# Kernel tuning notes

Measured on AMD Instinct MI355X. Metric: run time of the kernel, lower is better.

## Reference

```python
"""Hybrid interleaved decoder trunk: mLSTM (xLSTM) and RG-LRU (Griffin) token mixers.

Layer i uses token mixer (i mod 2): even layers -> chunkwise-parallel mLSTM matrix memory,
odd layers -> Griffin recurrent block (width-4 causal depthwise conv + RG-LRU, gelu gate branch).
Every layer: pre-RMSNorm -> token mixer -> residual add, pre-RMSNorm -> SwiGLU FFN -> residual add.
A final RMSNorm is applied after the last layer.

Input  x: (BATCH, SEQ, D_MODEL) float32
Output  : (BATCH, SEQ, D_MODEL)
"""
import jax, jax.numpy as jnp
from jax import lax

D_MODEL = 2048
BATCH = 2
SEQ = 8192
DEPTH = 2

N_MIXERS = 2
N_A_LAYERS = (DEPTH + 1) // 2
N_B_LAYERS = DEPTH // 2
EPS = 1e-6

M_HEADS = 8
M_QK_DIM = D_MODEL // 2
M_V_DIM = D_MODEL
M_DK = M_QK_DIM // M_HEADS
M_DV = M_V_DIM // M_HEADS
M_PROJ = 2 * M_QK_DIM + 2 * M_V_DIM + 2 * M_HEADS
M_CHUNK = 64

R_WIDTH = D_MODEL
R_BLOCKS = 8
R_BLOCK_W = R_WIDTH // R_BLOCKS
R_CONV_W = 4
R_C = 8.0

D_FF = ((8 * D_MODEL // 3 + 255) // 256) * 256


def rms_norm(x, g):
    xf = x.astype(jnp.float32)
    y = xf * lax.rsqrt(jnp.mean(xf * xf, axis=-1, keepdims=True) + EPS)
    return (y * g.astype(jnp.float32)).astype(x.dtype)


def swiglu(x, w_in, w_out):
    g, u = jnp.split(x @ w_in, 2, axis=-1)
    return (jax.nn.silu(g) * u) @ w_out


def mlstm_chunkwise(q, k, v, ig, lf):
    """Stabilised mLSTM in chunkwise-parallel form.
    q, k: (B,H,S,DK); v: (B,H,S,DV); ig (input-gate log values), lf (log forget): (B,H,S).
    Returns normalised hidden h_tilde: (B,H,S,DV). State C stored scaled by exp(-m)."""
    B, H, S, DK = q.shape
    DV = v.shape[-1]
    nc = S // M_CHUNK

    def to_chunks(t):
        return jnp.moveaxis(t.reshape(B, H, nc, M_CHUNK, *t.shape[3:]), 2, 0)

    qc, kc, vc, ic, fc = (to_chunks(t) for t in (q, k, v, ig, lf))
    causal = jnp.tril(jnp.ones((M_CHUNK, M_CHUNK), dtype=bool))

    def step(carry, xs):
        C, n, m = carry
        qb, kb, vb, ib, fb = xs
        b = jnp.cumsum(fb, axis=-1)
        dmat = b[..., :, None] - b[..., None, :] + ib[..., None, :]
        dmat = jnp.where(causal, dmat, -jnp.inf)
        m_inter = b + m[..., None]
        m_t = jnp.maximum(m_inter, jnp.max(dmat, axis=-1))
        w = jnp.exp(dmat - m_t[..., None])
        s = jnp.einsum('bhtd,bhsd->bhts', qb, kb) * w
        scale_inter = jnp.exp(m_inter - m_t)
        num = (jnp.einsum('bhts,bhsv->bhtv', s, vb)
               + scale_inter[..., None] * jnp.einsum('bhtd,bhdv->bhtv', qb, C))
        den = jnp.sum(s, axis=-1) + scale_inter * jnp.einsum('bhtd,bhd->bht', qb, n)
        h = num / jnp.maximum(jnp.abs(den), jnp.exp(-m_t))[..., None]
        b_last = b[..., -1]
        g = b_last[..., None] - b + ib
        m_new = jnp.maximum(b_last + m, jnp.max(g, axis=-1))
        wk = jnp.exp(g - m_new[..., None])
        decay = jnp.exp(b_last + m - m_new)
        kw = kb * wk[..., None]
        C_new = decay[..., None, None] * C + jnp.einsum('bhsd,bhsv->bhdv', kw, vb)
        n_new = decay[..., None] * n + jnp.sum(kw, axis=-2)
        return (C_new, n_new, m_new), h

    init = (jnp.zeros((B, H, DK, DV), jnp.float32),
            jnp.zeros((B, H, DK), jnp.float32),
            jnp.zeros((B, H), jnp.float32))
    _, hc = lax.scan(step, init, (qc, kc, vc, ic, fc))
    return jnp.moveaxis(hc, 0, 2).reshape(B, H, S, DV)


def mlstm_mixer(x, w_in, b_if, head_norm, w_out):
    B, S, _ = x.shape
    proj = x @ w_in
    q, k, v, o, if_pre = jnp.split(
        proj, [M_QK_DIM, 2 * M_QK_DIM, 2 * M_QK_DIM + M_V_DIM, 2 * M_QK_DIM + 2 * M_V_DIM], axis=-1)

    def heads(t, d):
        return t.reshape(B, S, M_HEADS, d).transpose(0, 2, 1, 3).astype(jnp.float32)

    qh = heads(q, M_DK)
    kh = heads(k, M_DK) * (M_DK ** -0.5)
    vh = heads(v, M_DV)
    gates = (if_pre + b_if).astype(jnp.float32).reshape(B, S, 2, M_HEADS)
    ig = gates[:, :, 0].transpose(0, 2, 1)
    lf = jax.nn.log_sigmoid(gates[:, :, 1]).transpose(0, 2, 1)
    h = mlstm_chunkwise(qh, kh, vh, ig, lf)
    h = h * lax.rsqrt(jnp.mean(h * h, axis=-1, keepdims=True) + EPS)
    h = h.transpose(0, 2, 1, 3).reshape(B, S, M_V_DIM) * head_norm.astype(jnp.float32)
    h = h * jax.nn.sigmoid(o.astype(jnp.float32))
    return h.astype(x.dtype) @ w_out


def causal_depthwise_conv(x, w, b):
    C = x.shape[-1]
    y = lax.conv_general_dilated(
        x, w[:, None, :].astype(x.dtype), window_strides=(1,),
        padding=[(R_CONV_W - 1, 0)], dimension_numbers=('NWC', 'WIO', 'NWC'),
        feature_group_count=C)
    return y + b


def rglru_mixer(x, w_in, conv_w, conv_b, gate_w, gate_b, a_param, w_out):
    B, S, _ = x.shape
    gate_branch, rec = jnp.split(x @ w_in, 2, axis=-1)
    rec = causal_depthwise_conv(rec, conv_w, conv_b)
    xb = rec.reshape(B, S, R_BLOCKS, R_BLOCK_W)
    gates = jnp.einsum('bsgi,gio->bsgo', xb, gate_w) + gate_b
    r_pre, i_pre = jnp.split(gates.astype(jnp.float32), 2, axis=-1)
    r = jax.nn.sigmoid(r_pre).reshape(B, S, R_WIDTH)
    i = jax.nn.sigmoid(i_pre).reshape(B, S, R_WIDTH)
    log_a = R_C * r * jax.nn.log_sigmoid(a_param.astype(jnp.float32))
    a = jnp.exp(log_a)
    mult = jnp.sqrt(-jnp.expm1(2.0 * log_a))
    u = mult * (i * rec.astype(jnp.float32))

    def combine(left, right):
        a1, b1 = left
        a2, b2 = right
        return a2 * a1, a2 * b1 + b2

    _, h = lax.associative_scan(combine, (a, u), axis=1)
    y = jax.nn.gelu(gate_branch.astype(jnp.float32)) * h
    return y.astype(x.dtype) @ w_out


def setup_inputs(seed: int = 0) -> dict:
    key = jax.random.key(seed)
    ks = jax.random.split(key, 20)
    f32 = jnp.float32

    def nrm(k, shape, scale):
        return jax.random.normal(k, shape, f32) * scale

    x = jax.random.normal(ks[0], (BATCH, SEQ, D_MODEL), f32)
    norm_mix = 1.0 + nrm(ks[1], (DEPTH, D_MODEL), 0.02)
    norm_ffn = 1.0 + nrm(ks[2], (DEPTH, D_MODEL), 0.02)
    norm_final = 1.0 + nrm(ks[3], (D_MODEL,), 0.02)

    m_w_in = nrm(ks[4], (N_A_LAYERS, D_MODEL, M_PROJ), D_MODEL ** -0.5)
    kb1, kb2 = jax.random.split(ks[5])
    m_b_if = jnp.concatenate([nrm(kb1, (N_A_LAYERS, M_HEADS), 0.1),
                              3.0 + nrm(kb2, (N_A_LAYERS, M_HEADS), 0.1)], axis=-1)
    m_head_norm = 1.0 + nrm(ks[6], (N_A_LAYERS, M_V_DIM), 0.02)
    m_w_out = nrm(ks[7], (N_A_LAYERS, M_V_DIM, D_MODEL), M_V_DIM ** -0.5)

    r_w_in = nrm(ks[8], (N_B_LAYERS, D_MODEL, 2 * R_WIDTH), D_MODEL ** -0.5)
    r_conv_w = nrm(ks[9], (N_B_LAYERS, R_CONV_W, R_WIDTH), R_CONV_W ** -0.5)
    r_conv_b = nrm(ks[10], (N_B_LAYERS, R_WIDTH), 0.02)
    r_gate_w = nrm(ks[11], (N_B_LAYERS, R_BLOCKS, R_BLOCK_W, 2 * R_BLOCK_W), R_BLOCK_W ** -0.5)
    r_gate_b = nrm(ks[12], (N_B_LAYERS, R_BLOCKS, 2 * R_BLOCK_W), 0.02)
    a_c = jax.random.uniform(ks[13], (N_B_LAYERS, R_WIDTH), f32, 0.9, 0.999)
    a_base = a_c ** (1.0 / R_C)
    r_a_param = jnp.log(a_base) - jnp.log1p(-a_base)
    r_w_out = nrm(ks[14], (N_B_LAYERS, R_WIDTH, D_MODEL), R_WIDTH ** -0.5)

    ffn_w_in = nrm(ks[15], (DEPTH, D_MODEL, 2 * D_FF), D_MODEL ** -0.5)
    ffn_w_out = nrm(ks[16], (DEPTH, D_FF, D_MODEL), D_FF ** -0.5)

    return {"x": x, "norm_mix": norm_mix, "norm_ffn": norm_ffn, "norm_final": norm_final,
            "m_w_in": m_w_in, "m_b_if": m_b_if, "m_head_norm": m_head_norm, "m_w_out": m_w_out,
            "r_w_in": r_w_in, "r_conv_w": r_conv_w, "r_conv_b": r_conv_b, "r_gate_w": r_gate_w,
            "r_gate_b": r_gate_b, "r_a_param": r_a_param, "r_w_out": r_w_out,
            "ffn_w_in": ffn_w_in, "ffn_w_out": ffn_w_out}


def reference(x, norm_mix, norm_ffn, norm_final, m_w_in, m_b_if, m_head_norm, m_w_out,
              r_w_in, r_conv_w, r_conv_b, r_gate_w, r_gate_b, r_a_param, r_w_out,
              ffn_w_in, ffn_w_out):
    h = x
    for layer in range(DEPTH):
        hn = rms_norm(h, norm_mix[layer])
        j = layer // N_MIXERS
        if layer % N_MIXERS == 0:
            mix = mlstm_mixer(hn, m_w_in[j], m_b_if[j], m_head_norm[j], m_w_out[j])
        else:
            mix = rglru_mixer(hn, r_w_in[j], r_conv_w[j], r_conv_b[j], r_gate_w[j],
                              r_gate_b[j], r_a_param[j], r_w_out[j])
        h = h + mix
        h = h + swiglu(rms_norm(h, norm_ffn[layer]), ffn_w_in[layer], ffn_w_out[layer])
    return rms_norm(h, norm_final)
```

## Files before the change

kernel.hip:

```cpp
#include <hip/hip_runtime.h>
#include <hip/hip_cooperative_groups.h>
#include <cstdio>
namespace cg = cooperative_groups;

namespace pg8 {
#define PG8_LAS __attribute__((address_space(3)))
typedef unsigned short bf16_t;
typedef short bf16x8 __attribute__((ext_vector_type(8)));
typedef float f32x4 __attribute__((ext_vector_type(4)));
typedef unsigned u32x4 __attribute__((ext_vector_type(4)));
constexpr int BM = 256, BK = 64, HALF = 128, HTB = HALF * BK * 2  , STAGE_BYTES = 8 * HTB, NXCD = 8, WGM = 8;

__host__ __device__ __forceinline__ int lds_byte(int r, int c) { const int st = (r >> 4) * 2 + (c >> 5), rr = r & 15, cc = c & 31, ob = rr * 64 + cc * 2; return st * 1024 + (ob ^ (((ob >> 9) & 1) << 5)); }
__host__ __device__ __forceinline__ void stage_rc(int b, int& R, int& C) { const int st = b / 1024, sb = b % 1024, swz = sb ^ (((sb >> 9) & 1) << 5); R = (st >> 1) * 16 + swz / 64; C = (st & 1) * 32 + (swz % 64) / 2; }
__host__ __device__ __forceinline__ int perm32(int rho) { const int n = rho >> 4, i = rho & 15; return 8 * (i >> 2) + 4 * n + (i & 3); }
struct Unit { int pm, pn, aoff; };
struct Gemm { const bf16_t* A; const bf16_t* Bt; int M, N, K, lda, ldb, wave; };
struct StaticOrder {
    int nM, nN, nwg, G, c;
    __host__ __device__ void init(int M, int N, int G_, int c_) { nM = M / BM; nN = N / BM; nwg = nM * nN; G = G_; c = c_; }
    __host__ __device__ bool next(int i, Unit& u) const {
        const long L = (long)i * G + c; if (L >= nwg) return false;
        int wgid = (int)L; { const int q = nwg / NXCD, r = nwg % NXCD, xcd = wgid % NXCD, off = wgid / NXCD; wgid = (xcd < r ? xcd * (q + 1) : r * (q + 1) + (xcd - r) * q) + off; }
        const int nig = WGM * nN, gid = wgid / nig, fm = gid * WGM, gsz = (nM - fm) < WGM ? (nM - fm) : WGM;
// ... 428 lines not shown
    float* IG = (float*)(a.ws + WS_IG); float* LF = (float*)(a.ws + WS_LF);
#pragma unroll
    for (int rr = 0; rr < 4; ++rr) { const int row = 4 * quad + rr; const float srow = shi(ss, row); const float rs = rsqrtf(srow * (1.0f / 2048.0f) + RMS_EPS);
        const float pre = acc[rr] * rs + bias; const int grow = row0 + row, b = grow >> 13, t = grow & 8191, h = n & 7; const size_t idx = (size_t)(b * 8 + h) * S_ + t;
        if (n < 8) IG[idx] = pre; else LF[idx] = logsigmoidf_(pre); }
}
__device__ __forceinline__ bool cvt_decode(KA a, int r, CvtJob& j) {
    constexpr int I0 = 32 * 192, I1 = 32 * 64, I2 = 32 * 352, I4 = 88 * 64, I6 = 32 * 128, I7 = 8 * 64, I8 = 32 * 64;
    j.gk = nullptr; j.mode = 0; j.K = 2048; j.ldn = 2048; j.N = 2048;
    if (r < I0) { j.W = a.in[I_MWIN]; j.ldn = 6160; j.N = 6144; j.WT = (bf16_t*)(a.ws + WS_WM_IN); j.mode = 1; j.gk = a.in[I_NMIX]; j.item = r; return true; } r -= I0;
    if (r < I1) { j.W = a.in[I_MWOUT]; j.WT = (bf16_t*)(a.ws + WS_WM_OUT); j.item = r; return true; } r -= I1;
    if (r < I2) { j.W = a.in[I_FWIN]; j.ldn = 11264; j.N = 11264; j.WT = (bf16_t*)(a.ws + WS_WF_IN0); j.mode = 2; j.gk = a.in[I_NFFN]; j.item = r; return true; } r -= I2;
    if (r < I2) { j.W = a.in[I_FWIN] + (size_t)2048 * 11264; j.ldn = 11264; j.N = 11264; j.WT = (bf16_t*)(a.ws + WS_WF_IN1); j.mode = 2; j.gk = a.in[I_NFFN] + 2048; j.item = r; return true; } r -= I2;
    if (r < I4) { j.W = a.in[I_FWOUT]; j.K = 5632; j.WT = (bf16_t*)(a.ws + WS_WF_OUT0); j.item = r; return true; } r -= I4;
    if (r < I4) { j.W = a.in[I_FWOUT] + (size_t)5632 * 2048; j.K = 5632; j.WT = (bf16_t*)(a.ws + WS_WF_OUT1); j.item = r; return true; } r -= I4;
    if (r < I6) { j.W = a.in[I_RWIN]; j.ldn = 4096; j.N = 4096; j.WT = (bf16_t*)(a.ws + WS_WR_IN); j.gk = a.in[I_NMIX] + 2048; j.item = r; return true; } r -= I6;
    if (r < I7) { const int blk = r >> 6; j.W = a.in[I_RGW] + (size_t)blk * 256 * 512; j.K = 256; j.ldn = 512; j.N = 512; j.WT = (bf16_t*)(a.ws + WS_WG) + (size_t)blk * 512 * 256; j.mode = 3; j.item = r & 63; return true; } r -= I7;
    if (r < I8) { j.W = a.in[I_RWOUT]; j.WT = (bf16_t*)(a.ws + WS_WR_OUT); j.item = r; return true; }
    return false;
}
__device__ __forceinline__ void prologue(KA a, LAS unsigned char* lds, int bid, int G, int lane, int wave) {
    LAS float* scr = (LAS float*)(lds + wave * 16384);
    for (int g0 = bid * 4; g0 < M_ / 16; g0 += G * 4) {
        const int grp = g0 + (wave & 3); f32x4 acc; float ss;
        x_half(a, grp, wave >> 2, lane, acc, ss);
        LAS float* xs = (LAS float*)(lds + (wave & 3) * 16384 + 12288) + lane * 5;
        if (wave >= 4) { xs[0] = acc[0]; xs[1] = acc[1]; xs[2] = acc[2]; xs[3] = acc[3]; xs[4] = ss; }
        __syncthreads();
        if (wave < 4) { acc[0] += xs[0]; acc[1] += xs[1]; acc[2] += xs[2]; acc[3] += xs[3]; ss += xs[4]; x_finish(a, grp, lane, acc, ss); }
        __syncthreads();
    }
    const int gw = wave * G + bid, NGW = G * 8;
    CvtJob j0, j1; CvtRegs r0, r1;
    int it = gw; bool ok0 = cvt_decode(a, it, j0), ok1;
    if (ok0) cvt_load(j0, r0, lane);
    while (ok0) {
        ok1 = cvt_decode(a, it + NGW, j1); if (ok1) cvt_load(j1, r1, lane);
        cvt_store(j0, r0, scr, lane);
        if (!ok1) break;
        it += 2 * NGW; ok0 = cvt_decode(a, it, j0); if (ok0) cvt_load(j0, r0, lane);
        cvt_store(j1, r1, scr, lane);
    }
}

__device__ __forceinline__ s16x4 tr16(const LAS short* p) { return __builtin_amdgcn_ds_read_tr16_b64_v4i16((LAS s16x4*)p); }
__device__ __forceinline__ bf16x8 tr_frag(const LAS short* T, int pitch, int krow0, int col0, int lane) {
    const int g = lane >> 4, q = (lane & 15) >> 2, p = lane & 3;
    const LAS short* a0 = T + (krow0 + 8 * g + q) * pitch + col0 + 4 * p;
    const s16x4 lo = tr16(a0), hi = tr16(a0 + 4 * pitch);
    bf16x8 r; r[0] = lo[0]; r[1] = lo[1]; r[2] = lo[2]; r[3] = lo[3]; r[4] = hi[0]; r[5] = hi[1]; r[6] = hi[2]; r[7] = hi[3]; return r;
}
constexpr int PQ = 136, PV = 264, PP = 72;
constexpr int L_Q = 0, L_K = 17408, L_KW = 34816, L_V = 52224, L_P = 86016, L_F = 95232;
constexpr int F_B = 0, F_PM = 64, F_SI = 128, F_HD = 192, F_N = 256, F_SSQ = 384;

struct ChunkGates { float a, pm, b, wk, decay, m_new, b_last; };
struct GateScan { float a, b, cm, b_last, cm_last; };
__device__ __forceinline__ GateScan gate_scan(float ig, float lf, int lane) {
    GateScan g; float b = lf;
#pragma unroll
    for (int o = 1; o < 64; o <<= 1) { const float t = shi(b, lane >= o ? lane - o : lane); if (lane >= o) b += t; }
    const float av = ig - b; float cm = av;
#pragma unroll
    for (int o = 1; o < 64; o <<= 1) { const float t = shi(cm, lane >= o ? lane - o : lane); if (lane >= o) cm = fmaxf(cm, t); }
    g.a = av; g.b = b; g.cm = cm; g.b_last = shi(b, 63); g.cm_last = shi(cm, 63); return g;
}
__device__ __forceinline__ ChunkGates gate_finish(const GateScan& s, float m) {
    ChunkGates g; g.a = s.a; g.b = s.b; g.pm = fmaxf(m, s.cm); g.b_last = s.b_last;
    const float pml = fmaxf(m, s.cm_last);
    g.wk = __expf(s.a - pml); g.decay = __expf(m - pml); g.m_new = s.b_last + pml; return g;
}
__device__ __forceinline__ u32x4 scale_bf16x8(u32x4 v, float w) {
    u32x4 o; o.x = cvt_pk_bf16(bf_lo(v.x) * w, bf_hi(v.x) * w); o.y = cvt_pk_bf16(bf_lo(v.y) * w, bf_hi(v.y) * w); o.z = cvt_pk_bf16(bf_lo(v.z) * w, bf_hi(v.z) * w); o.w = cvt_pk_bf16(bf_lo(v.w) * w, bf_hi(v.w) * w); return o;
}
__device__ __forceinline__ void state_update(f32x4 (&C)[8][2], const bf16x8 (&Vf)[2][2], const LAS short* KWs, float decay, int lane) {
#pragma unroll
    for (int db = 0; db < 8; ++db) {
#pragma unroll
        for (int vb = 0; vb < 2; ++vb) C[db][vb] = C[db][vb] * decay;
#pragma unroll
        for (int ks = 0; ks < 2; ++ks) { const bf16x8 A = tr_frag(KWs, PQ, 32 * ks, 16 * db, lane);
#pragma unroll
            for (int vb = 0; vb < 2; ++vb) C[db][vb] = __builtin_amdgcn_mfma_f32_16x16x32_bf16(A, Vf[vb][ks], C[db][vb], 0, 0, 0); } }
}
__device__ __forceinline__ void mlstm_local(KA a, LAS unsigned char* lds, int tid, int lane, int wave) {
    LAS short* KWs = (LAS short*)(lds + L_KW); LAS short* Vs = (LAS short*)(lds + L_V); LAS float* fv = (LAS float*)(lds + L_F);
    const bf16_t* Kg = (const bf16_t*)(a.ws + WS_R0 + 32 * MiB); const bf16_t* Vg = (const bf16_t*)(a.ws + WS_R1);
    const float* IG = (const float*)(a.ws + WS_IG); const float* LF = (const float*)(a.ws + WS_LF);
    for (int item = blockIdx.x; item < 256; item += gridDim.x) {
        const int bh = item >> 4, sc = item & 15, b = bh >> 3, h = bh & 7;
        f32x4 C[8][2];
#pragma unroll
        for (int db = 0; db < 8; ++db) { C[db][0] = (f32x4){0.f, 0.f, 0.f, 0.f}; C[db][1] = (f32x4){0.f, 0.f, 0.f, 0.f}; }
        float m = -1e30f, btot = 0.f;
        __syncthreads();
        if (tid < 128) fv[F_N + tid] = 0.f;
        u32x4 kreg[2], vreg[4]; float igr, lfr;
        { const size_t row0 = (size_t)b * S_ + sc * 512;
#pragma unroll
          for (int i = 0; i < 2; ++i) { const int p = tid + 512 * i, r = p >> 4, pc = p & 15; kreg[i] = *(const u32x4*)(Kg + (row0 + r) * 1024 + h * 128 + pc * 8); }
#pragma unroll
          for (int i = 0; i < 4; ++i) { const int p = tid + 512 * i, r = p >> 5, pc = p & 31; vreg[i] = *(const u32x4*)(Vg + (row0 + r) * 2048 + h * 256 + pc * 8); }
          igr = IG[(size_t)bh * S_ + sc * 512 + lane]; lfr = LF[(size_t)bh * S_ + sc * 512 + lane]; }
        GateScan gs = gate_scan(igr, lfr, lane);
        for (int ch = 0; ch < 8; ++ch) {
            const ChunkGates g = gate_finish(gs, m);
            __syncthreads();
#pragma unroll
            for (int i = 0; i < 2; ++i) { const int p = tid + 512 * i, r = p >> 4, pc = p & 15; *(LAS u32x4*)(KWs + r * PQ + pc * 8) = scale_bf16x8(kreg[i], shi(g.wk, r)); }
#pragma unroll
            for (int i = 0; i < 4; ++i) { const int p = tid + 512 * i, r = p >> 5, pc = p & 31; *(LAS u32x4*)(Vs + r * PV + pc * 8) = vreg[i]; }
            if (ch < 7) { const int t1 = sc * 512 + (ch + 1) * 64; const size_t row1 = (size_t)b * S_ + t1;
#pragma unroll
                for (int i = 0; i < 2; ++i) { const int p = tid + 512 * i, r = p >> 4, pc = p & 15; kreg[i] = *(const u32x4*)(Kg + (row1 + r) * 1024 + h * 128 + pc * 8); }
#pragma unroll
                for (int i = 0; i < 4; ++i) { const int p = tid + 512 * i, r = p >> 5, pc = p & 31; vreg[i] = *(const u32x4*)(Vg + (row1 + r) * 2048 + h * 256 + pc * 8); }
                igr = IG[(size_t)bh * S_ + t1 + lane]; lfr = LF[(size_t)bh * S_ + t1 + lane]; }
            __syncthreads();
            bf16x8 Vf[2][2];
#pragma unroll
            for (int vb = 0; vb < 2; ++vb)
#pragma unroll
                for (int ks = 0; ks < 2; ++ks) Vf[vb][ks] = tr_frag(Vs, PV, 32 * ks, 32 * wave + 16 * vb, lane);
            state_update(C, Vf, KWs, g.decay, lane);
            if (tid < 128) { float s = 0.f;
#pragma unroll 8
                for (int s_ = 0; s_ < 64; ++s_) s += bf2f((unsigned short)KWs[s_ * PQ + tid]);
                fv[F_N + tid] = g.decay * fv[F_N + tid] + s; }
            m = g.m_new; btot += g.b_last;
            if (ch < 7) gs = gate_scan(igr, lfr, lane);
        }
        float* CL = (float*)(a.ws + WS_CL) + (size_t)item * 32768;
#pragma unroll
        for (int db = 0; db < 8; ++db)
#pragma unroll
            for (int vb = 0; vb < 2; ++vb)
#pragma unroll
                for (int r = 0; r < 4; ++r) CL[((db * 2 + vb) * 4 + r) * 512 + tid] = C[db][vb][r];
        if (tid < 128) ((float*)(a.ws + WS_NL))[item * 128 + tid] = fv[F_N + tid];
        if (tid == 0) { ((float*)(a.ws + WS_ML))[item] = m; ((float*)(a.ws + WS_BT))[item] = btot; }
    }
}
__device__ __forceinline__ void mlstm_scan(KA a, LAS unsigned char* lds, int tid, int gtid, int nthr) {
    float* CL = (float*)(a.ws + WS_CL); float* NL = (float*)(a.ws + WS_NL);
    const float* ML = (const float*)(a.ws + WS_ML); const float* BT = (const float*)(a.ws + WS_BT); float* MS = (float*)(a.ws + WS_MS);
    LAS float* fdc = (LAS float*)lds; LAS float* fdl = fdc + 256;
    __syncthreads();
    if (tid < 16) { float m = 0.f, mlv[16], btv[16];
#pragma unroll
        for (int j = 0; j < 16; ++j) { mlv[j] = ML[tid * 16 + j]; btv[j] = BT[tid * 16 + j]; }
#pragma unroll
        for (int j = 0; j < 16; ++j) { const int item = tid * 16 + j; if (gtid < 16) MS[item] = m;
            const float mn = fmaxf(btv[j] + m, mlv[j]); fdc[item] = __expf(btv[j] + m - mn); fdl[item] = __expf(mlv[j] - mn); m = mn; } }
    __syncthreads();
    for (int e = gtid; e < 16 * 32896; e += nthr) { const int bh = e / 32896, idx = e - bh * 32896; float c = 0.f;
        float* p0 = idx < 32768 ? CL + (size_t)(bh * 16) * 32768 + idx : NL + (bh * 16) * 128 + (idx - 32768); const size_t pstep = idx < 32768 ? 32768 : 128;
        float loc[16];
#pragma unroll
        for (int j = 0; j < 16; ++j) loc[j] = p0[j * pstep];
#pragma unroll
        for (int j = 0; j < 16; ++j) { p0[j * pstep] = c; c = fdc[bh * 16 + j] * c + fdl[bh * 16 + j] * loc[j]; } }
}
__device__ __forceinline__ void mlstm_out(KA a, LAS unsigned char* lds, int tid, int lane_in, int wave) {
    LAS short* Qs = (LAS short*)(lds + L_Q); LAS short* Ks = (LAS short*)(lds + L_K); LAS short* KWs = (LAS short*)(lds + L_KW); LAS short* Vs = (LAS short*)(lds + L_V);
    LAS short* Ps = (LAS short*)(lds + L_P); LAS float* fv = (LAS float*)(lds + L_F);
    const bf16_t* Qg = (const bf16_t*)(a.ws + WS_R0); const bf16_t* Kg = (const bf16_t*)(a.ws + WS_R0 + 32 * MiB); const bf16_t* Vg = (const bf16_t*)(a.ws + WS_R1);
    const bf16_t* Og = (const bf16_t*)(a.ws + WS_R2); bf16_t* HG = (bf16_t*)(a.ws + WS_R3);
    const float* IG = (const float*)(a.ws + WS_IG); const float* LF = (const float*)(a.ws + WS_LF); const float* hnorm = a.in[I_MHN];
    for (int item = blockIdx.x; item < 256; item += gridDim.x) {
        const int bh = item >> 4, sc = item & 15, b = bh >> 3, h = bh & 7;
        f32x4 C[8][2];
        { const float* CL = (const float*)(a.ws + WS_CL) + (size_t)item * 32768;
#pragma unroll
          for (int db = 0; db < 8; ++db)
#pragma unroll
            for (int vb = 0; vb < 2; ++vb)
#pragma unroll
                for (int r = 0; r < 4; ++r) C[db][vb][r] = CL[((db * 2 + vb) * 4 + r) * 512 + tid]; }
        float m = ((const float*)(a.ws + WS_MS))[item];
        __syncthreads();
        if (tid < 128) fv[F_N + tid] = ((const float*)(a.ws + WS_NL))[item * 128 + tid];
        u32x4 qreg[2], kreg[2], vreg[4]; float igr, lfr;
        { const int lane = lane_in, tid = wave * 64 + lane; const size_t row0 = (size_t)b * S_ + sc * 512;
#pragma unroll
          for (int i = 0; i < 2; ++i) { const int p = tid + 512 * i, r = p >> 4, pc = p & 15; qreg[i] = *(const u32x4*)(Qg + (row0 + r) * 1024 + h * 128 + pc * 8); kreg[i] = *(const u32x4*)(Kg + (row0 + r) * 1024 + h * 128 + pc * 8); }
#pragma unroll
          for (int i = 0; i < 4; ++i) { const int p = tid + 512 * i, r = p >> 5, pc = p & 31; vreg[i] = *(const u32x4*)(Vg + (row0 + r) * 2048 + h * 256 + pc * 8); }
          igr = IG[(size_t)bh * S_ + sc * 512 + lane]; lfr = LF[(size_t)bh * S_ + sc * 512 + lane]; }
        GateScan gs = gate_scan(igr, lfr, lane_in);
        f32x4 hnr[2];
#pragma unroll
        for (int vb = 0; vb < 2; ++vb) hnr[vb] = *(const f32x4*)(hnorm + h * 256 + 32 * wave + 16 * vb + 4 * (lane_in >> 4));
        for (int ch = 0; ch < 8; ++ch) {
            const int lane = launder_v(lane_in), tid = wave * 64 + lane, l15 = lane & 15, g4 = lane >> 4;
            const int t0 = sc * 512 + ch * 64; const size_t row0 = (size_t)b * S_ + t0;
            const ChunkGates g = gate_finish(gs, m);
            const float si = __expf(m - g.pm);
            if (wave == 0) { fv[F_B + lane] = g.b; fv[F_PM + lane] = g.pm; fv[F_SI + lane] = si; }
#pragma unroll
            for (int i = 0; i < 2; ++i) { const int p = tid + 512 * i, r = p >> 4, pc = p & 15;
                *(LAS u32x4*)(Qs + r * PQ + pc * 8) = qreg[i]; *(LAS u32x4*)(Ks + r * PQ + pc * 8) = kreg[i]; *(LAS u32x4*)(KWs + r * PQ + pc * 8) = scale_bf16x8(kreg[i], shi(g.wk, r)); }
#pragma unroll
            for (int i = 0; i < 4; ++i) { const int p = tid + 512 * i, r = p >> 5, pc = p & 31; *(LAS u32x4*)(Vs + r * PV + pc * 8) = vreg[i]; }
            if (ch < 7) { const size_t row1 = row0 + 64;
#pragma unroll
                for (int i = 0; i < 2; ++i) { const int p = tid + 512 * i, r = p >> 4, pc = p & 15; qreg[i] = *(const u32x4*)(Qg + (row1 + r) * 1024 + h * 128 + pc * 8); kreg[i] = *(const u32x4*)(Kg + (row1 + r) * 1024 + h * 128 + pc * 8); }
#pragma unroll
                for (int i = 0; i < 4; ++i) { const int p = tid + 512 * i, r = p >> 5, pc = p & 31; vreg[i] = *(const u32x4*)(Vg + (row1 + r) * 2048 + h * 256 + pc * 8); }
                igr = IG[(size_t)bh * S_ + t0 + 64 + lane]; lfr = LF[(size_t)bh * S_ + t0 + 64 + lane]; }
            __syncthreads();
            { const int tb = wave >> 1, t = 16 * tb + l15; const float pm_t = shi(g.pm, t);
#pragma unroll
              for (int xx = 0; xx < 2; ++xx) { const int sb = 2 * (wave & 1) + xx; f32x4 sacc = {0.f, 0.f, 0.f, 0.f};
                if (sb <= tb) {
#pragma unroll
                    for (int ks = 0; ks < 4; ++ks) { const bf16x8 A = *(const LAS bf16x8*)(Ks + (16 * sb + l15) * PQ + 32 * ks + 8 * g4), B = *(const LAS bf16x8*)(Qs + t * PQ + 32 * ks + 8 * g4);
                        sacc = __builtin_amdgcn_mfma_f32_16x16x32_bf16(A, B, sacc, 0, 0, 0); } }
                float p[4];
#pragma unroll
                for (int r = 0; r < 4; ++r) { const int s = 16 * sb + 4 * g4 + r; const float a_s = shi(g.a, s); p[r] = (s <= t) ? sacc[r] * __expf(a_s - pm_t) : 0.f; }
                u32x2 w; w.x = cvt_pk_bf16(p[0], p[1]); w.y = cvt_pk_bf16(p[2], p[3]); *(LAS u32x2*)(Ps + t * PP + 16 * sb + 4 * g4) = w; } }
            __syncthreads();
            f32x4 acc[2][4];
#pragma unroll
            for (int vb = 0; vb < 2; ++vb)
#pragma unroll
                for (int tb = 0; tb < 4; ++tb) acc[vb][tb] = (f32x4){0.f, 0.f, 0.f, 0.f};
#pragma unroll
            for (int ks = 0; ks < 4; ++ks) { bf16x8 Cf[2];
#pragma unroll
                for (int vb = 0; vb < 2; ++vb) { u32x4 w; const f32x4 c0 = C[2 * ks][vb], c1 = C[2 * ks + 1][vb];
                    w.x = cvt_pk_bf16(c0[0], c0[1]); w.y = cvt_pk_bf16(c0[2], c0[3]); w.z = cvt_pk_bf16(c1[0], c1[1]); w.w = cvt_pk_bf16(c1[2], c1[3]); Cf[vb] = __builtin_bit_cast(bf16x8, w); }
#pragma unroll
                for (int tb = 0; tb < 4; ++tb) { const LAS short* qp = Qs + (16 * tb + l15) * PQ + 32 * ks + 4 * g4; const u32x2 q0 = *(const LAS u32x2*)qp, q1 = *(const LAS u32x2*)(qp + 16);
                    u32x4 qw; qw.x = q0.x; qw.y = q0.y; qw.z = q1.x; qw.w = q1.y; const bf16x8 Qf = __builtin_bit_cast(bf16x8, qw);
#pragma unroll
                    for (int vb = 0; vb < 2; ++vb) acc[vb][tb] = __builtin_amdgcn_mfma_f32_16x16x32_bf16(Cf[vb], Qf, acc[vb][tb], 0, 0, 0); } }
#pragma unroll
            for (int tb = 0; tb < 4; ++tb) { const float si_t = shi(si, 16 * tb + l15); acc[0][tb] = acc[0][tb] * si_t; acc[1][tb] = acc[1][tb] * si_t; }
            bf16x8 Vf[2][2];
#pragma unroll
            for (int vb = 0; vb < 2; ++vb)
#pragma unroll
                for (int ks = 0; ks < 2; ++ks) Vf[vb][ks] = tr_frag(Vs, PV, 32 * ks, 32 * wave + 16 * vb, lane);
#pragma unroll
            for (int ks = 0; ks < 2; ++ks)
#pragma unroll
                for (int tb = 0; tb < 4; ++tb) { const bf16x8 Pf = *(const LAS bf16x8*)(Ps + (16 * tb + l15) * PP + 32 * ks + 8 * g4);
#pragma unroll
                    for (int vb = 0; vb < 2; ++vb) acc[vb][tb] = __builtin_amdgcn_mfma_f32_16x16x32_bf16(Vf[vb][ks], Pf, acc[vb][tb], 0, 0, 0); }
            { const int t = tid >> 3, part = tid & 7; const u32x4 pw = *(const LAS u32x4*)(Ps + t * PP + 8 * part);
              const float psum = (bf_lo(pw.x) + bf_hi(pw.x)) + (bf_lo(pw.y) + bf_hi(pw.y)) + (bf_lo(pw.z) + bf_hi(pw.z)) + (bf_lo(pw.w) + bf_hi(pw.w));
              const u32x4 qa = *(const LAS u32x4*)(Qs + t * PQ + 16 * part), qb = *(const LAS u32x4*)(Qs + t * PQ + 16 * part + 8); const LAS float* nv = fv + F_N + 16 * part;
              float qn = bf_lo(qa.x) * nv[0] + bf_hi(qa.x) * nv[1] + bf_lo(qa.y) * nv[2] + bf_hi(qa.y) * nv[3] + bf_lo(qa.z) * nv[4] + bf_hi(qa.z) * nv[5] + bf_lo(qa.w) * nv[6] + bf_hi(qa.w) * nv[7]
                       + bf_lo(qb.x) * nv[8] + bf_hi(qb.x) * nv[9] + bf_lo(qb.y) * nv[10] + bf_hi(qb.y) * nv[11] + bf_lo(qb.z) * nv[12] + bf_hi(qb.z) * nv[13] + bf_lo(qb.w) * nv[14] + bf_hi(qb.w) * nv[15];
              float den = psum + fv[F_SI + t] * qn; den += shx(den, 1, lane); den += shx(den, 2, lane); den += shx(den, 4, lane);
              if (part == 0) fv[F_HD + t] = __builtin_amdgcn_rcpf(fmaxf(fabsf(den), __expf(-(fv[F_B + t] + fv[F_PM + t])))); }
            __syncthreads();
#pragma unroll
            for (int tb = 0; tb < 4; ++tb) { const float hd = fv[F_HD + 16 * tb + l15]; float ss = 0.f;
#pragma unroll
                for (int vb = 0; vb < 2; ++vb) { acc[vb][tb] = acc[vb][tb] * hd; const f32x4 v = acc[vb][tb]; ss += (v[0] * v[0] + v[1] * v[1]) + (v[2] * v[2] + v[3] * v[3]); }
                ss += shx(ss, 16, lane); ss += shx(ss, 32, lane);
                if (lane < 16) fv[F_SSQ + wave * 64 + 16 * tb + lane] = ss; }
            if (tid < 128) { float s = 0.f;
#pragma unroll 8
                for (int s_ = 0; s_ < 64; ++s_) s += bf2f((unsigned short)KWs[s_ * PQ + tid]);
                fv[F_N + tid] = g.decay * fv[F_N + tid] + s; }
            u32x2 owr[2][4];
#pragma unroll
            for (int tb = 0; tb < 4; ++tb)
#pragma unroll
                for (int vb = 0; vb < 2; ++vb) owr[vb][tb] = *(const u32x2*)(Og + (row0 + 16 * tb + l15) * 2048 + h * 256 + 32 * wave + 16 * vb + 4 * g4);
            state_update(C, Vf, KWs, g.decay, lane);
            __syncthreads();
#pragma unroll
            for (int tb = 0; tb < 4; ++tb) { const int t = 16 * tb + l15; float tot = 0.f;
#pragma unroll
                for (int w = 0; w < 8; ++w) tot += fv[F_SSQ + w * 64 + t];
                const float rs = rsqrtf(tot * (1.0f / 256.0f) + RMS_EPS);
#pragma unroll
                for (int vb = 0; vb < 2; ++vb) { const int col = h * 256 + 32 * wave + 16 * vb + 4 * g4; const f32x4 hn = hnr[vb];
                    const u32x2 ow = owr[vb][tb]; const f32x4 v = acc[vb][tb];
                    u32x2 w; w.x = cvt_pk_bf16(v[0] * rs * hn[0] * bf_lo(ow.x), v[1] * rs * hn[1] * bf_hi(ow.x)); w.y = cvt_pk_bf16(v[2] * rs * hn[2] * bf_lo(ow.y), v[3] * rs * hn[3] * bf_hi(ow.y));
                    *(u32x2*)(HG + (row0 + t) * 2048 + col) = w; } }
            m = g.m_new;
            if (ch < 7) gs = gate_scan(igr, lfr, lane);
        }
    }
}

__device__ __forceinline__ void rg_conv(KA a, int gtid, int nthr) {
    const bf16_t* REC = (const bf16_t*)(a.ws + WS_R1); bf16_t* XC = (bf16_t*)(a.ws + WS_R2); const float* cw = a.in[I_RCW]; const float* cb = a.in[I_RCB];
    for (int e = gtid; e < (M_ / 16) * 256; e += nthr) { const int rg = e >> 8, c0 = (e & 255) * 8, row0 = rg * 16, t0 = row0 & (S_ - 1);
        u32x4 v[19];
#pragma unroll
        for (int i = 0; i < 19; ++i) { if (t0 + i - 3 >= 0) v[i] = *(const u32x4*)(REC + (size_t)(row0 + i - 3) * 2048 + c0); else v[i] = (u32x4){0u, 0u, 0u, 0u}; }
        f32x4 w0[4], w1[4];
#pragma unroll
        for (int j = 0; j < 4; ++j) { w0[j] = *(const f32x4*)(cw + j * 2048 + c0); w1[j] = *(const f32x4*)(cw + j * 2048 + c0 + 4); }
        const f32x4 b0 = *(const f32x4*)(cb + c0), b1 = *(const f32x4*)(cb + c0 + 4);
#pragma unroll
        for (int r = 0; r < 16; ++r) { f32x4 o0 = b0, o1 = b1;
#pragma unroll
            for (int j = 0; j < 4; ++j) { const u32x4 x = v[r + j];
                o0[0] += w0[j][0] * bf_lo(x.x); o0[1] += w0[j][1] * bf_hi(x.x); o0[2] += w0[j][2] * bf_lo(x.y); o0[3] += w0[j][3] * bf_hi(x.y);
                o1[0] += w1[j][0] * bf_lo(x.z); o1[1] += w1[j][1] * bf_hi(x.z); o1[2] += w1[j][2] * bf_lo(x.w); o1[3] += w1[j][3] * bf_hi(x.w); }
            u32x4 w; w.x = cvt_pk_bf16(o0[0], o0[1]); w.y = cvt_pk_bf16(o0[2], o0[3]); w.z = cvt_pk_bf16(o1[0], o1[1]); w.w = cvt_pk_bf16(o1[2], o1[3]);
            *(u32x4*)(XC + (size_t)(row0 + r) * 2048 + c0) = w; } }
}
__device__ __forceinline__ void rg_scan1(KA a, int gtid, int nthr) {
    const bf16_t* LA = (const bf16_t*)(a.ws + WS_R3); const bf16_t* U = (const bf16_t*)(a.ws + WS_R1); float* SP = (float*)(a.ws + WS_SP); float* SH = (float*)(a.ws + WS_SH);
    for (int it = gtid; it < 131072; it += nthr) { const int c = (it & 1023) * 2, j = (it >> 10) & 63, b = it >> 16; const size_t base = ((size_t)b * S_ + j * 128) * 2048 + c;
        float h0 = 0.f, h1 = 0.f, s0 = 0.f, s1 = 0.f; unsigned la[2][16], uu[2][16];
#pragma unroll
        for (int t = 0; t < 16; ++t) { la[0][t] = *(const unsigned*)(LA + base + (size_t)t * 2048); uu[0][t] = *(const unsigned*)(U + base + (size_t)t * 2048); }
#pragma unroll
        for (int bt = 0; bt < 8; ++bt) { const int cur = bt & 1, nxt = cur ^ 1;
            if (bt < 7) {
#pragma unroll
                for (int t = 0; t < 16; ++t) { const size_t off = base + (size_t)((bt + 1) * 16 + t) * 2048; la[nxt][t] = *(const unsigned*)(LA + off); uu[nxt][t] = *(const unsigned*)(U + off); } }
#pragma unroll
            for (int t = 0; t < 16; ++t) { const float l0 = bf_lo(la[cur][t]), l1 = bf_hi(la[cur][t]); s0 += l0; s1 += l1; h0 = __expf(l0) * h0 + bf_lo(uu[cur][t]); h1 = __expf(l1) * h1 + bf_hi(uu[cur][t]); } }
        const size_t o = ((size_t)b * 64 + j) * 2048 + c; SP[o] = s0; SP[o + 1] = s1; SH[o] = h0; SH[o + 1] = h1; }
}
__device__ __forceinline__ void rg_scan2(KA a, int gtid, int nthr) {
    const bf16_t* LA = (const bf16_t*)(a.ws + WS_R3); const bf16_t* U = (const bf16_t*)(a.ws + WS_R1); const bf16_t* GG = (const bf16_t*)(a.ws + WS_R0); bf16_t* YB = (bf16_t*)(a.ws + WS_R2);
    const float* SP = (const float*)(a.ws + WS_SP); const float* SH = (const float*)(a.ws + WS_SH);
    for (int it = gtid; it < 131072; it += nthr) { const int c = (it & 1023) * 2, j = (it >> 10) & 63, b = it >> 16; const size_t base = ((size_t)b * S_ + j * 128) * 2048 + c;
        unsigned la[2][16], uu[2][16], gg[2][16];
#pragma unroll
        for (int t = 0; t < 16; ++t) { const size_t off = base + (size_t)t * 2048; la[0][t] = *(const unsigned*)(LA + off); uu[0][t] = *(const unsigned*)(U + off); gg[0][t] = *(const unsigned*)(GG + off); }
        float h0 = 0.f, h1 = 0.f;
        for (int j0 = 0; j0 < j; j0 += 8) { f32x2_ sp[8], sh[8];
#pragma unroll
            for (int q = 0; q < 8; ++q) { const size_t o = ((size_t)b * 64 + (j0 + q < j ? j0 + q : 0)) * 2048 + c; sp[q] = *(const f32x2_*)(SP + o); sh[q] = *(const f32x2_*)(SH + o); }
#pragma unroll
            for (int q = 0; q < 8; ++q) if (j0 + q < j) { h0 = __expf(sp[q].x) * h0 + sh[q].x; h1 = __expf(sp[q].y) * h1 + sh[q].y; } }
#pragma unroll
        for (int bt = 0; bt < 8; ++bt) { const int cur = bt & 1, nxt = cur ^ 1;
// ... 44 lines not shown
#endif
#ifndef REP_MLO
#define REP_MLO 1
#endif
#ifndef REP_PRO
#define REP_PRO 1
#endif
#ifndef REP_G1
#define REP_G1 1
#endif
#ifndef REP_ML
#define REP_ML 1
#endif
#ifndef REP_FFN
#define REP_FFN 1
#endif
#ifndef REP_RG
#define REP_RG 1
#endif
#ifndef REP_G5
#define REP_G5 1
#endif
#ifndef EXTRA_SYNC
#define EXTRA_SYNC 0
#endif
__global__ void __launch_bounds__(NTHR, 2) fwd_megakernel(Args a_by_value) {
    extern __shared__ __attribute__((aligned(16))) unsigned char lds_raw[];
    LAS unsigned char* lds = (LAS unsigned char*)lds_raw;
    cg::grid_group grid = cg::this_grid();
    if (threadIdx.x == 0) { ((volatile LAS unsigned*)(lds + LDS_MISC))[0] = 0u; ((volatile LAS unsigned*)(lds + LDS_MISC))[1] = 0u; }
    __syncthreads();
    const XcdBarrier xbar = xcd_barrier_post((unsigned*)(a_by_value.ws + WS_BAR), (volatile LAS unsigned*)(lds + LDS_MISC));
    const int wave0 = __builtin_amdgcn_readfirstlane(threadIdx.x >> 6);
#define KARGS() const __attribute__((address_space(4))) Args* kap_ = (const __attribute__((address_space(4))) Args*)__builtin_amdgcn_kernarg_segment_ptr(); asm volatile("" : "+s"(kap_)); KA a = *kap_
#define IDS() KARGS(); const int lane = launder_v(__builtin_amdgcn_mbcnt_hi(~0u, __builtin_amdgcn_mbcnt_lo(~0u, 0u))), wave = launder_s(wave0), tid = wave * 64 + lane, bid = launder_s(blockIdx.x), gtid = bid * NTHR + tid; (void)lane; (void)wave; (void)gtid
    const int G = gridDim.x, nthr = G * NTHR;
#define ssq ((float*)(a.ws + WS_SSQ))
#define HB ((bf16_t*)(a.ws + WS_HB))

    for (int rep = 0; rep < REP_PRO; ++rep) { { IDS(); prologue(a, lds, bid, G, lane, wave); }
    GRID_BAR(); }
    if (gridDim.x > 65536u) grid.sync();
    for (int rep = 0; rep < EXTRA_SYNC; ++rep) GRID_BAR();
#define GEMM_RES(AOFF, WOFF, KK, SSQI) { KARGS(); pg8::Gemm g{(const bf16_t*)(a.ws + (AOFF)), (const bf16_t*)(a.ws + (WOFF)), M_, 2048, (KK), (KK), (KK), wave0}; pg8::StaticOrder S; S.init(M_, 2048, G, (int)blockIdx.x); \
        pg8::EpiResidual E{HB, ssq + (size_t)(SSQI) * SSQ_STAGE}; pg8::gemm_phase<pg8::EpiResidual, pg8::StaticOrder, true, true>(lds, g, S, E); } GRID_BAR()
#define GEMM_FFN_IN(WOFF, SSQI) { KARGS(); pg8::Gemm g{HB, (const bf16_t*)(a.ws + (WOFF)), M_, 2 * DFF_, 2048, 2048, 2048, wave0}; pg8::StaticOrder S; S.init(M_, 2 * DFF_, G, (int)blockIdx.x); \
        pg8::EpiSwiglu E{(bf16_t*)(a.ws + WS_R0), ssq + (size_t)(SSQI) * SSQ_STAGE}; pg8::gemm_phase<pg8::EpiSwiglu, pg8::StaticOrder, true, true>(lds, g, S, E); } GRID_BAR()
    for (int rep = 0; rep < REP_G1; ++rep) { if (rep) GRID_BAR(); KARGS(); pg8::Gemm g{HB, (const bf16_t*)(a.ws + WS_WM_IN), M_, 6144, 2048, 2048, 2048, wave0}; pg8::StaticOrder S; S.init(M_, 6144, G, (int)blockIdx.x);
      pg8::EpiMlstmIn E{(bf16_t*)(a.ws + WS_R0), (bf16_t*)(a.ws + WS_R0 + 32 * MiB), (bf16_t*)(a.ws + WS_R1), (bf16_t*)(a.ws + WS_R2), ssq};
      pg8::gemm_phase<pg8::EpiMlstmIn, pg8::StaticOrder, true, true>(lds, g, S, E); }
    GRID_BAR();
    for (int rep = 0; rep < REP_ML * REP_MLL; ++rep) { { IDS(); mlstm_local(a, lds, tid, lane, wave); }
    GRID_BAR(); }
    { IDS(); mlstm_scan(a, lds, tid, gtid, nthr); }
    GRID_BAR();
    for (int rep = 0; rep < REP_ML * REP_MLO; ++rep) { { IDS(); mlstm_out(a, lds, tid, lane, wave); }
    GRID_BAR(); }
    GEMM_RES(WS_R3, WS_WM_OUT, 2048, 1);
    for (int rep = 0; rep < REP_FFN; ++rep) { GEMM_FFN_IN(WS_WF_IN0, 1); }
    for (int rep = 0; rep < REP_NULL; ++rep) { { KARGS(); pg8::Gemm g{HB, (const bf16_t*)(a.ws + WS_WF_IN0), M_, 2 * DFF_, 2048, 2048, 2048, wave0}; pg8::StaticOrder S; S.init(M_, 2 * DFF_, G, (int)blockIdx.x);
        pg8::EpiNull E{(float*)(a.ws + WS_SP)}; pg8::gemm_phase<pg8::EpiNull, pg8::StaticOrder, true, true>(lds, g, S, E); } GRID_BAR(); }
    GEMM_RES(WS_R0, WS_WF_OUT0, DFF_, 2);
    for (int rep = 0; rep < REP_G5; ++rep) { if (rep) GRID_BAR(); KARGS(); pg8::Gemm g{HB, (const bf16_t*)(a.ws + WS_WR_IN), M_, 4096, 2048, 2048, 2048, wave0}; pg8::StaticOrder S; S.init(M_, 4096, G, (int)blockIdx.x);
      pg8::EpiRgIn E{(bf16_t*)(a.ws + WS_R0), (bf16_t*)(a.ws + WS_R1), ssq + 2 * SSQ_STAGE};
      pg8::gemm_phase<pg8::EpiRgIn, pg8::StaticOrder, true, true>(lds, g, S, E); }
    GRID_BAR();
    for (int rep = 0; rep < REP_RG * REP_CONV; ++rep) { { IDS(); rg_conv(a, gtid, nthr); }
    GRID_BAR(); }
    for (int rep = 0; rep < REP_RG * REP_GATES; ++rep) { if (rep) GRID_BAR(); KARGS(); pg8::Gemm g{(const bf16_t*)(a.ws + WS_R2), (const bf16_t*)(a.ws + WS_WG), M_, 4096, 256, 2048, 256, wave0}; pg8::GateOrder S; S.init(M_, 4096, G, (int)blockIdx.x);
      pg8::EpiRgGates E{(const bf16_t*)(a.ws + WS_R2), (bf16_t*)(a.ws + WS_R3), (bf16_t*)(a.ws + WS_R1), a.in[I_RGB], a.in[I_RAP]};
      pg8::gemm_phase<pg8::EpiRgGates, pg8::GateOrder, true, true>(lds, g, S, E); }
    GRID_BAR();
    for (int rep = 0; rep < REP_RG * REP_SCAN; ++rep) { { IDS(); rg_scan1(a, gtid, nthr); }
    GRID_BAR(); }
    for (int rep = 0; rep < REP_RG * REP_SCAN; ++rep) { { IDS(); rg_scan2(a, gtid, nthr); }
    GRID_BAR(); }
    GEMM_RES(WS_R2, WS_WR_OUT, 2048, 3);
    for (int rep = 0; rep < REP_FFN; ++rep) { GEMM_FFN_IN(WS_WF_IN1, 3); }
    GEMM_RES(WS_R0, WS_WF_OUT1, DFF_, 4);
    { IDS(); final_norm(a, bid * 8 + wave, G * 8, lane); }
}

extern "C" void kernel_launch(void* const* d_in, const int* in_sizes, int n_in, void* d_out, int out_size, void* d_ws, size_t ws_size, hipStream_t stream) {
    static int grid = 0;
    if (grid == 0) {
        if (n_in != 17 || out_size != M_ * D_ || ws_size < WS_END) { fprintf(stderr, "kernel_launch: unexpected problem (n_in %d, out %d, ws %zu)\n", n_in, out_size, ws_size); grid = -1; return; }
        int dev = 0, cus = 0, per_cu = 0;
        hipGetDevice(&dev); hipDeviceGetAttribute(&cus, hipDeviceAttributeMultiprocessorCount, dev);
        hipFuncSetAttribute((const void*)fwd_megakernel, hipFuncAttributeMaxDynamicSharedMemorySize, LDS_BYTES);
        hipOccupancyMaxActiveBlocksPerMultiprocessor(&per_cu, (const void*)fwd_megakernel, NTHR, LDS_BYTES);
        if (per_cu < 1) { fprintf(stderr, "kernel_launch: occupancy query says %d blocks per CU\n", per_cu); per_cu = 1; }
        (void)hipGetLastError();
        grid = cus * 1;
    }
    if (grid < 0) return;
    Args a{};
    for (int i = 0; i < 17; ++i) a.in[i] = (const float*)d_in[i];
    a.out = (float*)d_out; a.ws = (unsigned char*)d_ws;
    (void)hipMemsetAsync((char*)d_ws + WS_BAR, 0, BAR_BYTES, stream);
    void* args[] = {&a};
    hipError_t e = hipLaunchCooperativeKernel((const void*)fwd_megakernel, dim3(grid), dim3(NTHR), args, LDS_BYTES, stream);
    if (e != hipSuccess) fprintf(stderr, "cooperative launch failed: %s (grid %d)\n", hipGetErrorString(e), grid);
}
```

Measured before the change: 3.191 ms.

## Precompute per-item gate scans in LDS, prefetch O gate tiles, simplify cross-chunk scan

In the mLSTM local and output phases, each block now runs the gate prefix scans for all eight chunks at item start, one chunk per wave in parallel, and stores them in a new LDS region. This takes the serial per-chunk gate scan and its global IG/LF loads off the chunk loop's critical path. The output phase also prefetches the next chunk's output-gate values one chunk ahead instead of loading them right before use. The cross-chunk state scan drops its single-block LDS prefix setup: each thread recomputes the running max and decay factors itself, which adds redundant exp work but removes two block barriers.

```diff
diff --git a/kernel.hip b/kernel.hip
--- a/kernel.hip
+++ b/kernel.hip
@@ -504,6 +504,7 @@
 }
 constexpr int PQ = 136, PV = 264, PP = 72;
 constexpr int L_Q = 0, L_K = 17408, L_KW = 34816, L_V = 52224, L_P = 86016, L_F = 95232;
+constexpr int L_G = 98816;
 constexpr int F_B = 0, F_PM = 64, F_SI = 128, F_HD = 192, F_N = 256, F_SSQ = 384;
 
 struct ChunkGates { float a, pm, b, wk, decay, m_new, b_last; };
@@ -521,6 +522,16 @@
     ChunkGates g; g.a = s.a; g.b = s.b; g.pm = fmaxf(m, s.cm); g.b_last = s.b_last;
     const float pml = fmaxf(m, s.cm_last);
     g.wk = __expf(s.a - pml); g.decay = __expf(m - pml); g.m_new = s.b_last + pml; return g;
+}
+__device__ __forceinline__ void item_gate_scans(const float* IG, const float* LF, size_t gbase, LAS unsigned char* lds, int lane, int wave) {
+    LAS float* gq = (LAS float*)(lds + L_G);
+    const GateScan s1 = gate_scan(IG[gbase + wave * 64 + lane], LF[gbase + wave * 64 + lane], lane);
+    gq[wave * 64 + lane] = s1.a; gq[512 + wave * 64 + lane] = s1.b; gq[1024 + wave * 64 + lane] = s1.cm;
+    if (lane == 0) { gq[1536 + 2 * wave] = s1.b_last; gq[1536 + 2 * wave + 1] = s1.cm_last; }
+}
+__device__ __forceinline__ GateScan chunk_scan_from_lds(LAS unsigned char* lds, int ch, int lane) {
+    const LAS float* gq = (const LAS float*)(lds + L_G); GateScan g;
+    g.a = gq[ch * 64 + lane]; g.b = gq[512 + ch * 64 + lane]; g.cm = gq[1024 + ch * 64 + lane]; g.b_last = gq[1536 + 2 * ch]; g.cm_last = gq[1536 + 2 * ch + 1]; return g;
 }
 __device__ __forceinline__ u32x4 scale_bf16x8(u32x4 v, float w) {
     u32x4 o; o.x = cvt_pk_bf16(bf_lo(v.x) * w, bf_hi(v.x) * w); o.y = cvt_pk_bf16(bf_lo(v.y) * w, bf_hi(v.y) * w); o.z = cvt_pk_bf16(bf_lo(v.z) * w, bf_hi(v.z) * w); o.w = cvt_pk_bf16(bf_lo(v.w) * w, bf_hi(v.w) * w); return o;
@@ -547,16 +558,17 @@
         float m = -1e30f, btot = 0.f;
         __syncthreads();
         if (tid < 128) fv[F_N + tid] = 0.f;
-        u32x4 kreg[2], vreg[4]; float igr, lfr;
+        item_gate_scans(IG, LF, (size_t)bh * S_ + sc * 512, lds, lane, wave);
+        u32x4 kreg[2], vreg[4];
         { const size_t row0 = (size_t)b * S_ + sc * 512;
 #pragma unroll
           for (int i = 0; i < 2; ++i) { const int p = tid + 512 * i, r = p >> 4, pc = p & 15; kreg[i] = *(const u32x4*)(Kg + (row0 + r) * 1024 + h * 128 + pc * 8); }
 #pragma unroll
           for (int i = 0; i < 4; ++i) { const int p = tid + 512 * i, r = p >> 5, pc = p & 31; vreg[i] = *(const u32x4*)(Vg + (row0 + r) * 2048 + h * 256 + pc * 8); }
-          igr = IG[(size_t)bh * S_ + sc * 512 + lane]; lfr = LF[(size_t)bh * S_ + sc * 512 + lane]; }
-        GateScan gs = gate_scan(igr, lfr, lane);
+        }
+        __syncthreads();
         for (int ch = 0; ch < 8; ++ch) {
-            const ChunkGates g = gate_finish(gs, m);
+            const ChunkGates g = gate_finish(chunk_scan_from_lds(lds, ch, lane), m);
             __syncthreads();
 #pragma unroll
             for (int i = 0; i < 2; ++i) { const int p = tid + 512 * i, r = p >> 4, pc = p & 15; *(LAS u32x4*)(KWs + r * PQ + pc * 8) = scale_bf16x8(kreg[i], shi(g.wk, r)); }
@@ -566,8 +578,7 @@
 #pragma unroll
                 for (int i = 0; i < 2; ++i) { const int p = tid + 512 * i, r = p >> 4, pc = p & 15; kreg[i] = *(const u32x4*)(Kg + (row1 + r) * 1024 + h * 128 + pc * 8); }
 #pragma unroll
-                for (int i = 0; i < 4; ++i) { const int p = tid + 512 * i, r = p >> 5, pc = p & 31; vreg[i] = *(const u32x4*)(Vg + (row1 + r) * 2048 + h * 256 + pc * 8); }
-                igr = IG[(size_t)bh * S_ + t1 + lane]; lfr = LF[(size_t)bh * S_ + t1 + lane]; }
+                for (int i = 0; i < 4; ++i) { const int p = tid + 512 * i, r = p >> 5, pc = p & 31; vreg[i] = *(const u32x4*)(Vg + (row1 + r) * 2048 + h * 256 + pc * 8); } }
             __syncthreads();
             bf16x8 Vf[2][2];
 #pragma unroll
@@ -580,7 +591,6 @@
                 for (int s_ = 0; s_ < 64; ++s_) s += bf2f((unsigned short)KWs[s_ * PQ + tid]);
                 fv[F_N + tid] = g.decay * fv[F_N + tid] + s; }
             m = g.m_new; btot += g.b_last;
-            if (ch < 7) gs = gate_scan(igr, lfr, lane);
         }
         float* CL = (float*)(a.ws + WS_CL) + (size_t)item * 32768;
 #pragma unroll
@@ -593,25 +603,17 @@
         if (tid == 0) { ((float*)(a.ws + WS_ML))[item] = m; ((float*)(a.ws + WS_BT))[item] = btot; }
     }
 }
-__device__ __forceinline__ void mlstm_scan(KA a, LAS unsigned char* lds, int tid, int gtid, int nthr) {
+__device__ __forceinline__ void mlstm_scan(KA a, int gtid, int nthr) {
     float* CL = (float*)(a.ws + WS_CL); float* NL = (float*)(a.ws + WS_NL);
     const float* ML = (const float*)(a.ws + WS_ML); const float* BT = (const float*)(a.ws + WS_BT); float* MS = (float*)(a.ws + WS_MS);
-    LAS float* fdc = (LAS float*)lds; LAS float* fdl = fdc + 256;
-    __syncthreads();
-    if (tid < 16) { float m = 0.f, mlv[16], btv[16];
-#pragma unroll
-        for (int j = 0; j < 16; ++j) { mlv[j] = ML[tid * 16 + j]; btv[j] = BT[tid * 16 + j]; }
-#pragma unroll
-        for (int j = 0; j < 16; ++j) { const int item = tid * 16 + j; if (gtid < 16) MS[item] = m;
-            const float mn = fmaxf(btv[j] + m, mlv[j]); fdc[item] = __expf(btv[j] + m - mn); fdl[item] = __expf(mlv[j] - mn); m = mn; } }
-    __syncthreads();
-    for (int e = gtid; e < 16 * 32896; e += nthr) { const int bh = e / 32896, idx = e - bh * 32896; float c = 0.f;
+    for (int e = gtid; e < 16 * 32896; e += nthr) { const int bh = e / 32896, idx = e - bh * 32896; float c = 0.f, m = 0.f;
         float* p0 = idx < 32768 ? CL + (size_t)(bh * 16) * 32768 + idx : NL + (bh * 16) * 128 + (idx - 32768); const size_t pstep = idx < 32768 ? 32768 : 128;
-        float loc[16];
-#pragma unroll
-        for (int j = 0; j < 16; ++j) loc[j] = p0[j * pstep];
-#pragma unroll
-        for (int j = 0; j < 16; ++j) { p0[j * pstep] = c; c = fdc[bh * 16 + j] * c + fdl[bh * 16 + j] * loc[j]; } }
+        float loc[16], ml[16], bt[16];
+#pragma unroll
+        for (int j = 0; j < 16; ++j) { loc[j] = p0[j * pstep]; ml[j] = ML[bh * 16 + j]; bt[j] = BT[bh * 16 + j]; }
+#pragma unroll
+        for (int j = 0; j < 16; ++j) { p0[j * pstep] = c; if (idx == 0) MS[bh * 16 + j] = m;
+            const float mn = fmaxf(bt[j] + m, ml[j]); c = __expf(bt[j] + m - mn) * c + __expf(ml[j] - mn) * loc[j]; m = mn; } }
 }
 __device__ __forceinline__ void mlstm_out(KA a, LAS unsigned char* lds, int tid, int lane_in, int wave) {
     LAS short* Qs = (LAS short*)(lds + L_Q); LAS short* Ks = (LAS short*)(lds + L_K); LAS short* KWs = (LAS short*)(lds + L_KW); LAS short* Vs = (LAS short*)(lds + L_V);
@@ -632,21 +634,25 @@
         float m = ((const float*)(a.ws + WS_MS))[item];
         __syncthreads();
         if (tid < 128) fv[F_N + tid] = ((const float*)(a.ws + WS_NL))[item * 128 + tid];
-        u32x4 qreg[2], kreg[2], vreg[4]; float igr, lfr;
+        item_gate_scans(IG, LF, (size_t)bh * S_ + sc * 512, lds, lane_in, wave);
+        u32x4 qreg[2], kreg[2], vreg[4]; u32x2 ocur[2][4];
         { const int lane = lane_in, tid = wave * 64 + lane; const size_t row0 = (size_t)b * S_ + sc * 512;
 #pragma unroll
           for (int i = 0; i < 2; ++i) { const int p = tid + 512 * i, r = p >> 4, pc = p & 15; qreg[i] = *(const u32x4*)(Qg + (row0 + r) * 1024 + h * 128 + pc * 8); kreg[i] = *(const u32x4*)(Kg + (row0 + r) * 1024 + h * 128 + pc * 8); }
 #pragma unroll
           for (int i = 0; i < 4; ++i) { const int p = tid + 512 * i, r = p >> 5, pc = p & 31; vreg[i] = *(const u32x4*)(Vg + (row0 + r) * 2048 + h * 256 + pc * 8); }
-          igr = IG[(size_t)bh * S_ + sc * 512 + lane]; lfr = LF[(size_t)bh * S_ + sc * 512 + lane]; }
-        GateScan gs = gate_scan(igr, lfr, lane_in);
+#pragma unroll
+          for (int tb = 0; tb < 4; ++tb)
+#pragma unroll
+            for (int vb = 0; vb < 2; ++vb) ocur[vb][tb] = *(const u32x2*)(Og + (row0 + 16 * tb + (lane & 15)) * 2048 + h * 256 + 32 * wave + 16 * vb + 4 * (lane >> 4)); }
+        __syncthreads();
         f32x4 hnr[2];
 #pragma unroll
         for (int vb = 0; vb < 2; ++vb) hnr[vb] = *(const f32x4*)(hnorm + h * 256 + 32 * wave + 16 * vb + 4 * (lane_in >> 4));
         for (int ch = 0; ch < 8; ++ch) {
             const int lane = launder_v(lane_in), tid = wave * 64 + lane, l15 = lane & 15, g4 = lane >> 4;
             const int t0 = sc * 512 + ch * 64; const size_t row0 = (size_t)b * S_ + t0;
-            const ChunkGates g = gate_finish(gs, m);
+            const ChunkGates g = gate_finish(chunk_scan_from_lds(lds, ch, lane), m);
             const float si = __expf(m - g.pm);
             if (wave == 0) { fv[F_B + lane] = g.b; fv[F_PM + lane] = g.pm; fv[F_SI + lane] = si; }
 #pragma unroll
@@ -659,7 +665,7 @@
                 for (int i = 0; i < 2; ++i) { const int p = tid + 512 * i, r = p >> 4, pc = p & 15; qreg[i] = *(const u32x4*)(Qg + (row1 + r) * 1024 + h * 128 + pc * 8); kreg[i] = *(const u32x4*)(Kg + (row1 + r) * 1024 + h * 128 + pc * 8); }
 #pragma unroll
                 for (int i = 0; i < 4; ++i) { const int p = tid + 512 * i, r = p >> 5, pc = p & 31; vreg[i] = *(const u32x4*)(Vg + (row1 + r) * 2048 + h * 256 + pc * 8); }
-                igr = IG[(size_t)bh * S_ + t0 + 64 + lane]; lfr = LF[(size_t)bh * S_ + t0 + 64 + lane]; }
+ }
             __syncthreads();
             { const int tb = wave >> 1, t = 16 * tb + l15; const float pm_t = shi(g.pm, t);
 #pragma unroll
@@ -719,11 +725,6 @@
 #pragma unroll 8
                 for (int s_ = 0; s_ < 64; ++s_) s += bf2f((unsigned short)KWs[s_ * PQ + tid]);
                 fv[F_N + tid] = g.decay * fv[F_N + tid] + s; }
-            u32x2 owr[2][4];
-#pragma unroll
-            for (int tb = 0; tb < 4; ++tb)
-#pragma unroll
-                for (int vb = 0; vb < 2; ++vb) owr[vb][tb] = *(const u32x2*)(Og + (row0 + 16 * tb + l15) * 2048 + h * 256 + 32 * wave + 16 * vb + 4 * g4);
             state_update(C, Vf, KWs, g.decay, lane);
             __syncthreads();
 #pragma unroll
@@ -733,11 +734,15 @@
                 const float rs = rsqrtf(tot * (1.0f / 256.0f) + RMS_EPS);
 #pragma unroll
                 for (int vb = 0; vb < 2; ++vb) { const int col = h * 256 + 32 * wave + 16 * vb + 4 * g4; const f32x4 hn = hnr[vb];
-                    const u32x2 ow = owr[vb][tb]; const f32x4 v = acc[vb][tb];
+                    const u32x2 ow = ocur[vb][tb]; const f32x4 v = acc[vb][tb];
                     u32x2 w; w.x = cvt_pk_bf16(v[0] * rs * hn[0] * bf_lo(ow.x), v[1] * rs * hn[1] * bf_hi(ow.x)); w.y = cvt_pk_bf16(v[2] * rs * hn[2] * bf_lo(ow.y), v[3] * rs * hn[3] * bf_hi(ow.y));
                     *(u32x2*)(HG + (row0 + t) * 2048 + col) = w; } }
             m = g.m_new;
-            if (ch < 7) gs = gate_scan(igr, lfr, lane);
+            if (ch < 7) {
+#pragma unroll
+                for (int tb = 0; tb < 4; ++tb)
+#pragma unroll
+                    for (int vb = 0; vb < 2; ++vb) ocur[vb][tb] = *(const u32x2*)(Og + (row0 + 64 + 16 * tb + l15) * 2048 + h * 256 + 32 * wave + 16 * vb + 4 * g4); }
         }
     }
 }
@@ -888,7 +893,7 @@
     GRID_BAR();
     for (int rep = 0; rep < REP_ML * REP_MLL; ++rep) { { IDS(); mlstm_local(a, lds, tid, lane, wave); }
     GRID_BAR(); }
-    { IDS(); mlstm_scan(a, lds, tid, gtid, nthr); }
+    { IDS(); mlstm_scan(a, gtid, nthr); }
     GRID_BAR();
     for (int rep = 0; rep < REP_ML * REP_MLO; ++rep) { { IDS(); mlstm_out(a, lds, tid, lane, wave); }
     GRID_BAR(); }
```

Result: no change. 3.166 ms (-0.8%).
